# Kernel optimization log

Hardware: AMD Instinct MI355X
Metric: run time of the kernel (lower is better)

## Reference

```python
"""Two-layer hybrid decoder trunk (YOCO-style dual path), adaLN-conditioned.

Layer 0 (mixer A): pre-RMSNorm + adaLN -> short gated convolution
    y = W_out( B * conv_w3( C * (W_in x) ) ), with a causal depthwise width-3 conv,
    followed by a squared-ReLU MLP sub-layer.
Shared K/V: computed once from the residual stream after the last A layer
    (RMSNorm + adaLN shift/scale -> one combined projection that yields the K/V of
    all three NSA branches; compressed keys/values come from an MLP over
    overlapping blocks; keys get per-head RMS norm).
Layer 1 (mixer B): pre-RMSNorm + adaLN -> native sparse attention with
    compressed-block, gathered top-k selected-block and sliding-window branches,
    combined by learned sigmoid gates, then a squared-ReLU MLP sub-layer.
Every sub-layer: x <- x + gate(c) * f(rmsnorm(x) * (1 + scale(c)) + shift(c)).
No positional encoding (NoPE); everything is causal.

Inputs: x (BATCH, SEQ, D_MODEL), c (BATCH, D_MODEL), plus parameters.
Output: (BATCH, SEQ, D_MODEL).
"""
import jax, jax.numpy as jnp
from jax import lax
import numpy as np

D_MODEL = 1024
BATCH = 8
SEQ = 2048
DEPTH = 2

N_A_LAYERS = DEPTH // 2
N_B_LAYERS = DEPTH - N_A_LAYERS
CONV_WIDTH = 3
D_FF = 4 * D_MODEL
HEAD_DIM = 64
N_HEADS = D_MODEL // HEAD_DIM
N_KV_GROUPS = 4
HEADS_PER_GROUP = N_HEADS // N_KV_GROUPS
N_BRANCH = 3
CMP_BLOCK = 32
CMP_STRIDE = 16
CMP_HIDDEN = 4 * HEAD_DIM
SEL_BLOCK = 64
N_SEL = 16
WINDOW = 512
Q_BLOCK = 64
EPS = 1e-6
NEG = -1e30
BIG = 1e30


def rms_norm(x, gain):
    xf = x.astype(jnp.float32)
    y = xf * lax.rsqrt(jnp.mean(xf * xf, axis=-1, keepdims=True) + EPS)
    return (y * gain.astype(jnp.float32)).astype(x.dtype)


def modulate(h, shift, scale):
    return h * (1 + scale[:, None, :]) + shift[:, None, :]


def masked_softmax(s, mask):
    s = jnp.where(mask, s.astype(jnp.float32), NEG)
    p = jnp.where(mask, jnp.exp(s - jnp.max(s, axis=-1, keepdims=True)), 0.0)
    return p / jnp.maximum(jnp.sum(p, axis=-1, keepdims=True), 1e-30)


def short_conv_mixer(h, w_in, conv_w, w_out):
    gate_b, gate_c, u = jnp.split(h @ w_in, 3, axis=-1)
    v = gate_c * u
    v = lax.conv_general_dilated(
        v, conv_w[:, None, :], window_strides=(1,),
        padding=[(CONV_WIDTH - 1, 0)],
        dimension_numbers=("NWC", "WIO", "NWC"),
        feature_group_count=v.shape[-1])
    return (gate_b * v) @ w_out


def squared_relu_mlp(h, w1, w2):
    return jnp.square(jax.nn.relu(h @ w1)) @ w2


def n_compressed(seq):
    return (seq - CMP_BLOCK) // CMP_STRIDE + 1


def cmp_to_sel_matrix(seq):
    n_cmp, n_sel = n_compressed(seq), seq // SEL_BLOCK
    c0 = np.arange(n_cmp)[:, None] * CMP_STRIDE
    s0 = np.arange(n_sel)[None, :] * SEL_BLOCK
    ov = np.minimum(c0 + CMP_BLOCK, s0 + SEL_BLOCK) - np.maximum(c0, s0)
    return (np.clip(ov, 0, None) / CMP_BLOCK).astype(np.float32)


def shared_kv(h, w_kv, k_gain, cmp_pe, cmp_w1, cmp_w2):
    B, S, _ = h.shape
    kv = (h @ w_kv).reshape(B, S, 2 * N_BRANCH, N_KV_GROUPS, HEAD_DIM)
    kv = kv.transpose(2, 0, 3, 1, 4)
    kc_raw, vc_raw, ks, vs, kw, vw = kv[0], kv[1], kv[2], kv[3], kv[4], kv[5]
    n_cmp = n_compressed(S)
    idx = np.arange(n_cmp)[:, None] * CMP_STRIDE + np.arange(CMP_BLOCK)[None, :]

    def compress(t, pe, w1, w2):
        blk = t[:, :, idx, :] + pe
        blk = blk.reshape(B, N_KV_GROUPS, n_cmp, CMP_BLOCK * HEAD_DIM)
        return jax.nn.gelu(blk @ w1) @ w2

    kc = rms_norm(compress(kc_raw, cmp_pe[0], cmp_w1[0], cmp_w2[0]), k_gain[0])
    vc = compress(vc_raw, cmp_pe[1], cmp_w1[1], cmp_w2[1])
    ks = rms_norm(ks, k_gain[1])
    kw = rms_norm(kw, k_gain[2])
    pad = ((0, 0), (0, 0), (WINDOW, 0), (0, 0))
    return kc, vc, ks, vs, jnp.pad(kw, pad), jnp.pad(vw, pad)


def nsa_attention(h, w_qg, q_gain, w_o, kc, vc, ks, vs, kw, vw):
    B, S, _ = h.shape
    G, Hg = N_KV_GROUPS, HEADS_PER_GROUP
    qg = h @ w_qg
    q = qg[..., :N_HEADS * HEAD_DIM].reshape(B, S, N_HEADS, HEAD_DIM)
    q = rms_norm(q, q_gain) * (HEAD_DIM ** -0.5)
    q = q.reshape(B, S, G, Hg, HEAD_DIM).transpose(0, 2, 3, 1, 4)
    gates = jax.nn.sigmoid(qg[..., N_HEADS * HEAD_DIM:].astype(jnp.float32))
    gates = gates.reshape(B, S, G, Hg, N_BRANCH).transpose(0, 2, 3, 1, 4)

    n_cmp = kc.shape[2]
    n_sel = S // SEL_BLOCK
    n_top = min(N_SEL, n_sel)
    cmp_map = jnp.asarray(cmp_to_sel_matrix(S))
    cmp_end = jnp.arange(n_cmp) * CMP_STRIDE + CMP_BLOCK - 1
    sel_ids = jnp.arange(n_sel)
    b_ix = jnp.arange(B)[:, None, None, None]
    g_ix = jnp.arange(G)[None, :, None, None]

    def query_block(s0):
        qb = lax.dynamic_slice_in_dim(q, s0, Q_BLOCK, axis=3)
        gb = lax.dynamic_slice_in_dim(gates, s0, Q_BLOCK, axis=3)
        t = s0 + jnp.arange(Q_BLOCK)
        sc = jnp.einsum("bgkqd,bgnd->bgkqn", qb, kc)
        p_cmp = masked_softmax(sc, cmp_end[None, :] <= t[:, None])
        o_cmp = jnp.einsum("bgkqn,bgnd->bgkqd", p_cmp.astype(vc.dtype), vc)
        imp = jnp.einsum("bgkqn,nj->bgqj", p_cmp, cmp_map)
        cur = t[:, None] // SEL_BLOCK
        forced = (sel_ids[None] == 0) | (sel_ids[None] == cur) | (sel_ids[None] == cur - 1)
        causal = sel_ids[None] * SEL_BLOCK <= t[:, None]
        score = jnp.where(forced, BIG, jnp.where(causal, imp, NEG))
        _, top = lax.top_k(score, n_top)
        tok = (top[..., None] * SEL_BLOCK + jnp.arange(SEL_BLOCK)).reshape(
            B, G, Q_BLOCK, n_top * SEL_BLOCK)
        k_sel = ks[b_ix, g_ix, tok]
        v_sel = vs[b_ix, g_ix, tok]
        ss = jnp.einsum("bgkqd,bgqmd->bgkqm", qb, k_sel)
        p_sel = masked_softmax(ss, (tok <= t[:, None])[:, :, None])
        o_sel = jnp.einsum("bgkqm,bgqmd->bgkqd", p_sel.astype(v_sel.dtype), v_sel)
        k_win = lax.dynamic_slice_in_dim(kw, s0, WINDOW + Q_BLOCK, axis=2)
        v_win = lax.dynamic_slice_in_dim(vw, s0, WINDOW + Q_BLOCK, axis=2)
        kpos = s0 - WINDOW + jnp.arange(WINDOW + Q_BLOCK)
        wmask = ((kpos[None] <= t[:, None]) & (kpos[None] > t[:, None] - WINDOW)
                 & (kpos[None] >= 0))
        sw = jnp.einsum("bgkqd,bgnd->bgkqn", qb, k_win)
        p_win = masked_softmax(sw, wmask)
        o_win = jnp.einsum("bgkqn,bgnd->bgkqd", p_win.astype(v_win.dtype), v_win)
        o = gb[..., 0:1] * o_cmp + gb[..., 1:2] * o_sel + gb[..., 2:3] * o_win
        return o.astype(qb.dtype)

    starts = jnp.arange(S // Q_BLOCK) * Q_BLOCK
    out = lax.map(query_block, starts)
    out = out.transpose(1, 0, 4, 2, 3, 5).reshape(B, S, N_HEADS * HEAD_DIM)
    return out @ w_o


def setup_inputs(seed: int = 0) -> dict:
    key = jax.random.key(seed)
    ks = jax.random.split(key, 24)
    D, G = D_MODEL, N_KV_GROUPS
    nrm = jax.random.normal
    f32 = jnp.float32
    return {
        "x": nrm(ks[0], (BATCH, SEQ, D), f32),
        "c": nrm(ks[1], (BATCH, D), f32),
        "norm_gain": 1.0 + 0.1 * nrm(ks[2], (DEPTH, 2, D), f32),
        "w_ada": 0.5 * D ** -0.5 * nrm(ks[3], (DEPTH, D, 6 * D), f32),
        "b_ada": 0.01 * nrm(ks[4], (DEPTH, 6 * D), f32),
        "w_a_in": D ** -0.5 * nrm(ks[5], (N_A_LAYERS, D, 3 * D), f32),
        "conv_w": CONV_WIDTH ** -0.5 * nrm(ks[6], (N_A_LAYERS, CONV_WIDTH, D), f32),
        "w_a_out": D ** -0.5 * nrm(ks[7], (N_A_LAYERS, D, D), f32),
        "w_qg": D ** -0.5 * nrm(ks[8], (N_B_LAYERS, D, N_HEADS * HEAD_DIM + N_BRANCH * N_HEADS), f32),
        "q_gain": 1.0 + 0.1 * nrm(ks[9], (N_B_LAYERS, HEAD_DIM), f32),
        "w_o": (N_HEADS * HEAD_DIM) ** -0.5 * nrm(ks[10], (N_B_LAYERS, N_HEADS * HEAD_DIM, D), f32),
        "kv_norm_gain": 1.0 + 0.1 * nrm(ks[11], (D,), f32),
        "w_ada_kv": 0.5 * D ** -0.5 * nrm(ks[12], (D, 2 * D), f32),
        "b_ada_kv": 0.01 * nrm(ks[13], (2 * D,), f32),
        "w_kv": D ** -0.5 * nrm(ks[14], (D, 2 * N_BRANCH * G * HEAD_DIM), f32),
        "k_gain": 1.0 + 0.1 * nrm(ks[15], (N_BRANCH, HEAD_DIM), f32),
        "cmp_pe": 0.2 * nrm(ks[16], (2, CMP_BLOCK, HEAD_DIM), f32),
        "cmp_w1": (CMP_BLOCK * HEAD_DIM) ** -0.5 * nrm(ks[17], (2, CMP_BLOCK * HEAD_DIM, CMP_HIDDEN), f32),
        "cmp_w2": CMP_HIDDEN ** -0.5 * nrm(ks[18], (2, CMP_HIDDEN, HEAD_DIM), f32),
        "w_mlp1": D ** -0.5 * nrm(ks[19], (DEPTH, D, D_FF), f32),
        "w_mlp2": D_FF ** -0.5 * nrm(ks[20], (DEPTH, D_FF, D), f32),
    }


def reference(x, c, norm_gain, w_ada, b_ada, w_a_in, conv_w, w_a_out, w_qg, q_gain, w_o,
              kv_norm_gain, w_ada_kv, b_ada_kv, w_kv, k_gain, cmp_pe, cmp_w1, cmp_w2,
              w_mlp1, w_mlp2):
    c_act = jax.nn.silu(c)
    kvs = None
    for i in range(DEPTH):
        mod = c_act @ w_ada[i] + b_ada[i]
        sh1, sc1, g1, sh2, sc2, g2 = jnp.split(mod, 6, axis=-1)
        if i == N_A_LAYERS:
            sh_kv, sc_kv = jnp.split(c_act @ w_ada_kv + b_ada_kv, 2, axis=-1)
            h_kv = modulate(rms_norm(x, kv_norm_gain), sh_kv, sc_kv)
            kvs = shared_kv(h_kv, w_kv, k_gain, cmp_pe, cmp_w1, cmp_w2)
        h = modulate(rms_norm(x, norm_gain[i, 0]), sh1, sc1)
        if i < N_A_LAYERS:
            mix = short_conv_mixer(h, w_a_in[i], conv_w[i], w_a_out[i])
        else:
            j = i - N_A_LAYERS
            mix = nsa_attention(h, w_qg[j], q_gain[j], w_o[j], *kvs)
        x = x + g1[:, None, :] * mix
        h = modulate(rms_norm(x, norm_gain[i, 1]), sh2, sc2)
        x = x + g2[:, None, :] * squared_relu_mlp(h, w_mlp1[i], w_mlp2[i])
    return x
```

## Files before the change

kernel.hip:

```cpp
#include <hip/hip_runtime.h>
#include <cstdio>
#include <cstdint>
#include <cmath>

#ifndef MK_N_LAUNCHES
#define MK_N_LAUNCHES 1
#endif
constexpr int N_PHASES = 13;

#define LAS __attribute__((address_space(3)))
typedef unsigned short bf16_t;
typedef short bf16x8 __attribute__((ext_vector_type(8)));
typedef short s16x4 __attribute__((ext_vector_type(4)));
typedef float f32x2 __attribute__((ext_vector_type(2)));
typedef float f32x4 __attribute__((ext_vector_type(4)));
typedef float f32x16 __attribute__((ext_vector_type(16)));
typedef unsigned u32x4 __attribute__((ext_vector_type(4)));
typedef unsigned u32x2 __attribute__((ext_vector_type(2)));
typedef __bf16 bf16x2_t __attribute__((ext_vector_type(2)));

constexpr int BATCH = 8, SEQ = 2048, DM = 1024, FF = 4096, M_TOK = BATCH * SEQ;
constexpr int NKVQ = 2816;
constexpr float EPS = 1e-6f;
constexpr float QSCALE = 0.125f * 1.4426950408889634f;
// ... 118 lines not shown
            for (int b = 0; b < 2; ++b)
#pragma unroll
                for (int m = 0; m < 4; ++m)
#pragma unroll
                    for (int n = 0; n < 2; ++n) acc[a][b][m][n] = (f32x4){0.f, 0.f, 0.f, 0.f};
        cur = nxt; cA = nA; cB = nB; ++ui;
        if (wr == 1) PG8_BAR;
    }
    PG8_WAIT_V(0);
    PG8_BAR;
#undef PG8_SA
#undef PG8_SB
#undef PG8_STAGE
#undef PG8_LDA
#undef PG8_LDB
#undef PG8_MMA
#undef PG8_WAIT_V
#undef PG8_WAIT_L
#undef PG8_BAR
#undef PG8_SCHED
#undef PG8_ABASE
}

typedef f32x4 Acc[2][2][4][2];

struct EpiAin {
    static constexpr bool PERM = true;
    static constexpr bool HAS_PRE = false; struct Pre {};
    unsigned char* slab0;
    const float* conv_w;
    __device__ __forceinline__ void operator()(const Acc& acc, const Unit& u, int wr, int wc, int fr, int fq) const {
        const int rip0 = wr * 64 + fr;
        const int row0 = (u.pm & 7) * BM + rip0;
        unsigned char* slab = slab0 + (size_t)(u.pm >> 3) * SLAB;
        bf16_t* V = (bf16_t*)(slab + SO_V);
        if (u.pn < 4) {
            bf16_t* Y = (bf16_t*)(slab + SO_Y); bf16_t* GBH = (bf16_t*)(slab + SO_GB) + (size_t)(u.pm & 7) * 2 * DM;
            const int col0 = u.pn * BM + wc * 32 + 8 * fq;
#pragma unroll
            for (int bj = 0; bj < 2; ++bj) { const int cw = col0 + bj * HALF;
                f32x4 w0[2], w1[2], w2[2];
#pragma unroll
                for (int n = 0; n < 2; ++n) { w0[n] = *(const f32x4*)(conv_w + cw + 4 * n); w1[n] = *(const f32x4*)(conv_w + DM + cw + 4 * n); w2[n] = *(const f32x4*)(conv_w + 2 * DM + cw + 4 * n); }
#pragma unroll
                for (int ai = 0; ai < 2; ++ai)
#pragma unroll
                    for (int mp = 0; mp < 2; ++mp) {
                        u32x4 vr[2][3];
#pragma unroll
                        for (int mm = 0; mm < 2; ++mm) { const int rip = rip0 + ai * HALF + (2 * mp + mm) * 16; const bf16_t* vp = V + (size_t)(row0 + ai * HALF + (2 * mp + mm) * 16) * DM + cw;
#pragma unroll
                            for (int k = 0; k < 3; ++k) vr[mm][k] = (rip >= 2) ? *(const u32x4*)(vp - (size_t)k * DM) : (u32x4){0u, 0u, 0u, 0u}; }
                        asm volatile("" : "+v"(vr[0][0]), "+v"(vr[0][1]), "+v"(vr[0][2]), "+v"(vr[1][0]), "+v"(vr[1][1]), "+v"(vr[1][2]));
#pragma unroll
                        for (int mm = 0; mm < 2; ++mm) { const int m = 2 * mp + mm; const int rip = rip0 + ai * HALF + m * 16;
                            const f32x4 g0 = acc[ai][bj][m][0], g1 = acc[ai][bj][m][1];
                            u32x4 w;
                            if (rip >= 2) {
                                const u32x4 a = vr[mm][0], b1 = vr[mm][1], b2 = vr[mm][2];
                                const f32x4 v0a = (f32x4){bf_lo(a.x), bf_hi(a.x), bf_lo(a.y), bf_hi(a.y)}, v0b = (f32x4){bf_lo(a.z), bf_hi(a.z), bf_lo(a.w), bf_hi(a.w)};
                                const f32x4 v1a = (f32x4){bf_lo(b1.x), bf_hi(b1.x), bf_lo(b1.y), bf_hi(b1.y)}, v1b = (f32x4){bf_lo(b1.z), bf_hi(b1.z), bf_lo(b1.w), bf_hi(b1.w)};
                                const f32x4 v2a = (f32x4){bf_lo(b2.x), bf_hi(b2.x), bf_lo(b2.y), bf_hi(b2.y)}, v2b = (f32x4){bf_lo(b2.z), bf_hi(b2.z), bf_lo(b2.w), bf_hi(b2.w)};
                                const f32x4 ya = g0 * (w2[0] * v0a + w1[0] * v1a + w0[0] * v2a), yb = g1 * (w2[1] * v0b + w1[1] * v1b + w0[1] * v2b);
                                w.x = cvtpk(ya[0], ya[1]); w.y = cvtpk(ya[2], ya[3]); w.z = cvtpk(yb[0], yb[1]); w.w = cvtpk(yb[2], yb[3]);
                                *(u32x4*)(Y + (size_t)(row0 + ai * HALF + m * 16) * DM + cw) = w;
                            } else {
                                w.x = cvtpk(g0[0], g0[1]); w.y = cvtpk(g0[2], g0[3]); w.z = cvtpk(g1[0], g1[1]); w.w = cvtpk(g1[2], g1[3]);
                                *(u32x4*)(GBH + (size_t)rip * DM + cw) = w;
                            } } }
            }
        } else {
            const int col0 = (u.pn - 4) * HALF + wc * 32 + 8 * fq;
#pragma unroll
            for (int ai = 0; ai < 2; ++ai)
#pragma unroll
                for (int m = 0; m < 4; ++m) { bf16_t* rowp = V + (size_t)(row0 + ai * HALF + m * 16) * DM + col0;
                    const f32x4 v0 = acc[ai][0][m][0] * acc[ai][1][m][0], v1 = acc[ai][0][m][1] * acc[ai][1][m][1];
                    u32x4 w; w.x = cvtpk(v0[0], v0[1]); w.y = cvtpk(v0[2], v0[3]); w.z = cvtpk(v1[0], v1[1]); w.w = cvtpk(v1[2], v1[3]);
                    *(u32x4*)rowp = w; }
        }
    }
};

constexpr int RB_F32 = 2, RB_NA2 = 2, RB_NA1 = 4, RB_NA0 = 8;
template <int NA, int INM, int OUTM> struct EpiRes {
    static constexpr bool PERM = true;
    const void* xin; void* xout; const float* gate; int gate_stride;
    const float* gain0; const float* sc0; int sc0_stride; bf16_t* A0;
    const float* gain1; const float* sc1; int sc1_stride; bf16_t* A1;
    float* sumsq;
    const float* gain_in; const float* sc_in; int sc_in_stride;
    __device__ __forceinline__ void operator()(const Acc& acc, const Unit& u, int wr, int wc, int fr, int fq) const {
        constexpr bool IN16 = INM != 0;
        constexpr int RB = !IN16 ? RB_F32 : (NA >= 2 ? RB_NA2 : (NA == 1 ? RB_NA1 : RB_NA0));
        const int b = u.pm >> 3;
        const int row0 = u.pm * BM + wr * 64 + fr, col0 = u.pn * BM + wc * 32 + 8 * fq;
        const size_t tbase = (size_t)u.pm * BM * DM + (size_t)u.pn * BM;
        const unsigned loff = (unsigned)((wr * 64 + fr) * DM + wc * 32 + 8 * fq);
        f32x4 gv[2][2], a0[2][2], a1[2][2], ia[2][2];
#pragma unroll
        for (int h = 0; h < 8 / RB; ++h) {
            f32x4 xr[IN16 ? 1 : RB][2][2]; u32x4 xh[IN16 ? RB : 1][2];
#pragma unroll
            for (int qq = 0; qq < RB; ++qq)
#pragma unroll
                for (int bj = 0; bj < 2; ++bj) { const int q = h * RB + qq; const size_t o = tbase + (size_t)(((q >> 2) * HALF + (q & 3) * 16) * DM + bj * HALF);
                    if constexpr (IN16) xh[qq][bj] = __builtin_nontemporal_load((const u32x4*)(((const bf16_t*)xin + o) + loff));
                    else { xr[qq][bj][0] = __builtin_nontemporal_load((const f32x4*)(((const float*)xin + o) + loff)); xr[qq][bj][1] = __builtin_nontemporal_load((const f32x4*)(((const float*)xin + o + 4) + loff)); } }
            if (h == 0) {
#pragma unroll
                for (int bj = 0; bj < 2; ++bj)
#pragma unroll
                    for (int n = 0; n < 2; ++n) { const int c = col0 + bj * HALF + 4 * n;
                        gv[bj][n] = *(const f32x4*)(gate + (size_t)b * gate_stride + c);
                        if (NA >= 1) a0[bj][n] = *(const f32x4*)(gain0 + c) * (*(const f32x4*)(sc0 + (size_t)b * sc0_stride + c) + 1.0f);
                        if (NA >= 2) a1[bj][n] = *(const f32x4*)(gain1 + c) * (*(const f32x4*)(sc1 + (size_t)b * sc1_stride + c) + 1.0f);
                        if (INM == 2) { const f32x4 t = *(const f32x4*)(gain_in + c) * (*(const f32x4*)(sc_in + (size_t)b * sc_in_stride + c) + 1.0f); ia[bj][n] = (f32x4){1.0f / t[0], 1.0f / t[1], 1.0f / t[2], 1.0f / t[3]}; } }
            }
#pragma unroll
            for (int qq = 0; qq < RB; ++qq)
#pragma unroll
                for (int bj = 0; bj < 2; ++bj) {
                    if constexpr (IN16) asm volatile("" : "+v"(xh[qq][bj]));
                    else asm volatile("" : "+v"(xr[qq][bj][0]), "+v"(xr[qq][bj][1])); }
#pragma unroll
            for (int qq = 0; qq < RB; ++qq) { const int q = h * RB + qq, ai = q >> 2, m = q & 3; const int row = row0 + ai * HALF + m * 16; const size_t off = tbase + (size_t)((ai * HALF + m * 16) * DM); float ss = 0.f;
#pragma unroll
                for (int bj = 0; bj < 2; ++bj) { const size_t o = off + bj * HALF;
                    f32x4 x0, x1;
                    if constexpr (IN16) { const u32x4 w = xh[qq][bj]; x0 = (f32x4){bf_lo(w.x), bf_hi(w.x), bf_lo(w.y), bf_hi(w.y)}; x1 = (f32x4){bf_lo(w.z), bf_hi(w.z), bf_lo(w.w), bf_hi(w.w)}; }
                    else { x0 = xr[qq][bj][0]; x1 = xr[qq][bj][1]; }
                    if (INM == 2) { x0 = x0 * ia[bj][0]; x1 = x1 * ia[bj][1]; }
                    x0 = x0 + gv[bj][0] * acc[ai][bj][m][0]; x1 = x1 + gv[bj][1] * acc[ai][bj][m][1];
                    if (OUTM == 0) { *(f32x4*)(((float*)xout + o) + loff) = x0; *(f32x4*)(((float*)xout + o + 4) + loff) = x1; }
                    if (NA >= 1) { ss += ((x0[0] * x0[0] + x0[1] * x0[1]) + (x0[2] * x0[2] + x0[3] * x0[3])) + ((x1[0] * x1[0] + x1[1] * x1[1]) + (x1[2] * x1[2] + x1[3] * x1[3]));
                        const f32x4 t0 = x0 * a0[bj][0], t1 = x1 * a0[bj][1]; u32x4 w; w.x = cvtpk(t0[0], t0[1]); w.y = cvtpk(t0[2], t0[3]); w.z = cvtpk(t1[0], t1[1]); w.w = cvtpk(t1[2], t1[3]); *(u32x4*)((A0 + o) + loff) = w; }
                    if (NA >= 2) { const f32x4 t0 = x0 * a1[bj][0], t1 = x1 * a1[bj][1]; u32x4 w; w.x = cvtpk(t0[0], t0[1]); w.y = cvtpk(t0[2], t0[3]); w.z = cvtpk(t1[0], t1[1]); w.w = cvtpk(t1[2], t1[3]); *(u32x4*)((A1 + o) + loff) = w; } }
                if (NA >= 1) { ss += __shfl_xor(ss, 16); ss += __shfl_xor(ss, 32); if (fq == 0) unsafeAtomicAdd(sumsq + row, ss); } }
        }
    }
};

struct EpiMlp1 {
    static constexpr bool PERM = true;
    bf16_t* H; const float* bias; const float* sumsq;
    __device__ __forceinline__ void operator()(const Acc& acc, const Unit& u, int wr, int wc, int fr, int fq) const {
        const int b = u.pm >> 3;
        const int row0 = u.pm * BM + wr * 64 + fr, col0 = u.pn * BM + wc * 32 + 8 * fq;
        f32x4 bv[2][2];
#pragma unroll
        for (int bj = 0; bj < 2; ++bj)
#pragma unroll
            for (int n = 0; n < 2; ++n) bv[bj][n] = *(const f32x4*)(bias + (size_t)b * FF + col0 + bj * HALF + 4 * n);
        float ssv[8];
#pragma unroll
        for (int q = 0; q < 8; ++q) ssv[q] = sumsq[row0 + (q >> 2) * HALF + (q & 3) * 16];
        asm volatile("" : "+v"(ssv[0]), "+v"(ssv[1]), "+v"(ssv[2]), "+v"(ssv[3]), "+v"(ssv[4]), "+v"(ssv[5]), "+v"(ssv[6]), "+v"(ssv[7]));
#pragma unroll
        for (int ai = 0; ai < 2; ++ai)
#pragma unroll
            for (int m = 0; m < 4; ++m) { const int row = row0 + ai * HALF + m * 16; const float rs = rsqrtf(ssv[ai * 4 + m] * (1.0f / DM) + EPS);
                bf16_t* rowp = H + (size_t)row * FF + col0;
#pragma unroll
                for (int bj = 0; bj < 2; ++bj) { f32x4 v0 = acc[ai][bj][m][0] * rs + bv[bj][0], v1 = acc[ai][bj][m][1] * rs + bv[bj][1];
#pragma unroll
                    for (int e = 0; e < 4; ++e) { const float r0 = fmaxf(v0[e], 0.f), r1 = fmaxf(v1[e], 0.f); v0[e] = r0 * r0; v1[e] = r1 * r1; }
                    u32x4 w; w.x = cvtpk(v0[0], v0[1]); w.y = cvtpk(v0[2], v0[3]); w.z = cvtpk(v1[0], v1[1]); w.w = cvtpk(v1[2], v1[3]);
                    *(u32x4*)(rowp + bj * HALF) = w; } }
    }
};

struct EpiKVQ {
    static constexpr bool PERM = true;
    unsigned char* slab0; const float* bias; const float* sumsq; const float* k_gain; const float* q_gain;
    __device__ __forceinline__ void operator()(const Acc& acc, const Unit& u, int wr, int wc, int fr, int fq) const {
        const int b = u.pm >> 3, pn = u.pn;
        const int row0 = u.pm * BM + wr * 64 + fr;
        unsigned char* slab = slab0 + (size_t)b * SLAB;
        bf16_t* KV = (bf16_t*)(slab + SO_KV); bf16_t* Q = (bf16_t*)(slab + SO_Q); float* gates = (float*)(slab + SO_GATES);
        f32x4 bv[2][2];
#pragma unroll
        for (int bj = 0; bj < 2; ++bj)
#pragma unroll
            for (int n = 0; n < 2; ++n) bv[bj][n] = *(const f32x4*)(bias + (size_t)b * NKVQ + pn * BM + bj * HALF + wc * 32 + 8 * fq + 4 * n);
        float ssv[8];
#pragma unroll
        for (int q = 0; q < 8; ++q) ssv[q] = sumsq[row0 + (q >> 2) * HALF + (q & 3) * 16];
        asm volatile("" : "+v"(ssv[0]), "+v"(ssv[1]), "+v"(ssv[2]), "+v"(ssv[3]), "+v"(ssv[4]), "+v"(ssv[5]), "+v"(ssv[6]), "+v"(ssv[7]));
        if (pn == 10) {
            if (wc < 2) {
#pragma unroll
                for (int ai = 0; ai < 2; ++ai)
#pragma unroll
                    for (int m = 0; m < 4; ++m) { const int row = row0 + ai * HALF + m * 16; const float rs = rsqrtf(ssv[ai * 4 + m] * (1.0f / DM) + EPS);
#pragma unroll
                        for (int n = 0; n < 2; ++n) { const int c = wc * 32 + 8 * fq + 4 * n;
                            if (c < 48) { const f32x4 v = acc[ai][0][m][n] * rs + bv[0][n]; f32x4 o;
#pragma unroll
                                for (int e = 0; e < 4; ++e) o[e] = 1.0f / (1.0f + __expf(-v[e]));
                                *(f32x4*)(gates + (size_t)(row & (SEQ - 1)) * 48 + c) = o; } } }
            }
            return;
        }
        const bool is_q = pn >= 6;
        const bool do_norm = is_q || pn == 2 || pn == 4;
        f32x4 gn[2][2];
        { const float* gp = is_q ? q_gain : (k_gain + (pn == 2 ? 64 : 128)); const float sc = is_q ? QSCALE : 1.0f;
#pragma unroll
          for (int bj = 0; bj < 2; ++bj)
#pragma unroll
              for (int n = 0; n < 2; ++n) gn[bj][n] = do_norm ? *(const f32x4*)(gp + 32 * bj + 8 * fq + 4 * n) * sc : (f32x4){1.f, 1.f, 1.f, 1.f}; }
#pragma unroll
        for (int ai = 0; ai < 2; ++ai)
#pragma unroll
            for (int m = 0; m < 4; ++m) { const int row = row0 + ai * HALF + m * 16; const float rs = rsqrtf(ssv[ai * 4 + m] * (1.0f / DM) + EPS);
                f32x4 v[2][2]; float ss = 0.f;
#pragma unroll
                for (int bj = 0; bj < 2; ++bj)
#pragma unroll
                    for (int n = 0; n < 2; ++n) { v[bj][n] = acc[ai][bj][m][n] * rs + bv[bj][n]; const f32x4 t = v[bj][n]; ss += (t[0] * t[0] + t[1] * t[1]) + (t[2] * t[2] + t[3] * t[3]); }
                float hs = 1.0f;
                if (do_norm) { ss += __shfl_xor(ss, 16); ss += __shfl_xor(ss, 32); hs = rsqrtf(ss * (1.0f / 64.0f) + EPS); }
// ... 756 lines not shown
        float gb[8], v0[8], v1[8], v2[8], y[8];
        unpack8(*(const u32x4*)(GBH + (size_t)rr * DM + cc), gb);
        unpack8(*(const u32x4*)(V + (size_t)srow * DM + cc), v0);
        if (srow >= 1) unpack8(*(const u32x4*)(V + (size_t)(srow - 1) * DM + cc), v1); else {
#pragma unroll
            for (int e = 0; e < 8; ++e) v1[e] = 0.f; }
        if (srow >= 2) unpack8(*(const u32x4*)(V + (size_t)(srow - 2) * DM + cc), v2); else {
#pragma unroll
            for (int e = 0; e < 8; ++e) v2[e] = 0.f; }
#pragma unroll
        for (int e = 0; e < 8; ++e) y[e] = gb[e] * (a.conv_w[2 * DM + cc + e] * v0[e] + a.conv_w[DM + cc + e] * v1[e] + a.conv_w[cc + e] * v2[e]);
        u32x4 w; w.x = cvtpk(y[0], y[1]); w.y = cvtpk(y[2], y[3]); w.z = cvtpk(y[4], y[5]); w.w = cvtpk(y[6], y[7]);
        *(u32x4*)(Y + (size_t)srow * DM + cc) = w;
    }
}

__global__ void __launch_bounds__(NWAVES * 64, 2) yoco_fwd(Args args) {
    extern __shared__ __attribute__((aligned(16))) unsigned char lds_raw[];
    LAS unsigned char* lds = (LAS unsigned char*)lds_raw;
    const int tid = threadIdx.x, lane = tid & 63, wave = __builtin_amdgcn_readfirstlane(tid >> 6);
    const int G = gridDim.x, bx = blockIdx.x;
    int vcu = (G % 8 == 0) ? (bx % 8) * (G / 8) + bx / 8 : bx;
    int cid = bx;
    const int gw = vcu * NWAVES + wave, NGW = G * NWAVES;
    unsigned char* ws = args.ws;
    const int lo = args.ph_lo, hi = args.ph_hi;
    volatile LAS unsigned* MISC = (volatile LAS unsigned*)(lds + LDS_BYTES - 256);
    if (tid < 8) MISC[tid] = 0u;
    __syncthreads();
    XcdBarrier bar; bar.bar = (unsigned*)(ws + WS_BAR); bar.x = 0; bar.st = MISC;
    if (hi - lo > 1) bar = xcd_barrier_post((unsigned*)(ws + WS_BAR), MISC);
#define IN(k) (lo <= (k) && (k) < hi)
#define SEAM(k) do { if (IN(k) && IN((k) + 1)) xcd_barrier(bar); } while (0)
#define LSEAM(k) do { if (IN(k) && IN((k) + 1)) { if (local_ok) xcd_local_barrier(bar); else xcd_barrier(bar); } } while (0)
    bool local_ok = false;
    float* MOD0 = (float*)(ws + WS_MOD0); float* MOD1 = (float*)(ws + WS_MOD1); float* MODKV = (float*)(ws + WS_MODKV);
    float* SS1 = (float*)(ws + WS_SS1); float* SS2 = (float*)(ws + WS_SS2); float* SS3 = (float*)(ws + WS_SS3);
    bf16_t* A1 = (bf16_t*)(ws + WS_A1); bf16_t* A2 = (bf16_t*)(ws + WS_A2);
    bf16_t* HB = (bf16_t*)(ws + WS_H);

    if (IN(0)) {
        p0_mods(args, lds, vcu, G);
        LAS float* scr = (LAS float*)(lds + wave * 16384);
        for (int it = gw; it < TI_TOTAL; it += NGW) p0_item(args, it, scr, lane);
    }
    SEAM(0);
    if (IN(1)) {
        for (int m = gw; m < M_TOK / 2; m += NGW) p1_norm_row2(args, 2 * m, lane);
        for (int it = gw; it < (2 * FF + NKVQ) / 16 + 512; it += NGW) {
            const int n = it * 16;
            if (n < FF) p1_bias_task((const bf16_t*)(ws + WS_WM1), n, MOD0 + 3072, 6144, (float*)(ws + WS_BM1L0), FF, lane);
            else if (n < 2 * FF) p1_bias_task((const bf16_t*)(ws + WS_WM1) + (size_t)FF * DM, n - FF, MOD1 + 3072, 6144, (float*)(ws + WS_BM1L1), FF, lane);
            else if (n < 2 * FF + 1536) p1_bias_task((const bf16_t*)(ws + WS_WKVQ), n - 2 * FF, MODKV, 2048, (float*)(ws + WS_BKVQ), NKVQ, lane);
            else if (n < 2 * FF + NKVQ) p1_bias_task((const bf16_t*)(ws + WS_WKVQ), n - 2 * FF, MOD1, 6144, (float*)(ws + WS_BKVQ), NKVQ, lane);
            else p1_pebias(args, it - (2 * FF + NKVQ) / 16, lane);
        }
    }
    SEAM(1);
    if (hi - lo > 1 && lo <= 1) {
        local_ok = MISC[3] != 0u;
        if (local_ok) { const int x = (int)MISC[4], rk = (int)MISC[2]; vcu = x * 32 + rk; cid = rk * 8 + x; }
    }
    if (IN(2)) {
        pg8::Gemm g{A2, A2, 1 << 30, (const bf16_t*)(ws + WS_WAIN), M_TOK, 3072, DM, (size_t)SEQ * DM * 2}; pg8::StaticOrder S; S.init_ain(G, cid);
        pg8::EpiAin E{ws + WS_R, args.conv_w};
        pg8::gemm_phase(lds, g, S, E);
    }
    LSEAM(2);
    if (IN(4)) {
        pg8::Gemm g{(const bf16_t*)(ws + WS_R + SO_Y), (const bf16_t*)(ws + WS_R + SO_Y), 1 << 30, (const bf16_t*)(ws + WS_WAOUT), M_TOK, DM, DM, SLAB}; pg8::StaticOrder S; S.init(M_TOK, DM, G, cid);
        { pg8::Unit fu; for (int i = 0; S.next(i, fu); ++i) p4_fixup(args, fu.pm); asm volatile("s_waitcnt vmcnt(0)" ::: "memory"); __syncthreads(); }
        pg8::EpiRes<1, 0, 2> E{args.x, nullptr, MOD0 + 2048, 6144, args.norm_gain + 1024, MOD0 + 4096, 6144, A1, nullptr, nullptr, 0, nullptr, SS1, nullptr, nullptr, 0};
        pg8::gemm_phase(lds, g, S, E);
    }
    LSEAM(4);
    if (IN(5)) {
        pg8::Gemm g{A1, A1, 1 << 30, (const bf16_t*)(ws + WS_WM1), M_TOK, FF, DM, (size_t)SEQ * DM * 2}; pg8::StaticOrder S; S.init(M_TOK, FF, G, cid);
        pg8::EpiMlp1 E{HB, (const float*)(ws + WS_BM1L0), SS1};
        pg8::gemm_phase(lds, g, S, E);
    }
    LSEAM(5);
    if (IN(6)) {
        pg8::Gemm g{HB, HB, 1 << 30, (const bf16_t*)(ws + WS_WM2), M_TOK, DM, FF, (size_t)SEQ * FF * 2}; pg8::StaticOrder S; S.init(M_TOK, DM, G, cid);
        pg8::EpiRes<2, 2, 2> E{A1, nullptr, MOD0 + 5120, 6144, args.kv_norm_gain, MODKV + 1024, 2048, A1, args.norm_gain + 2048, MOD1 + 1024, 6144, A2, SS2, args.norm_gain + 1024, MOD0 + 4096, 6144};
        pg8::gemm_phase(lds, g, S, E);
    }
    LSEAM(6);
    if (IN(7)) {
        pg8::Gemm g{A1, A2, 6, (const bf16_t*)(ws + WS_WKVQ), M_TOK, NKVQ, DM, (size_t)SEQ * DM * 2}; pg8::StaticOrder S; S.init(M_TOK, NKVQ, G, cid);
        pg8::EpiKVQ E{ws + WS_R, (const float*)(ws + WS_BKVQ), SS2, args.k_gain, args.q_gain};
        pg8::gemm_phase(lds, g, S, E);
    }
    LSEAM(7);
    if (IN(8)) { for (int v = vcu; v < 256; v += G) { const int rk = v & 31; p8_unit(args, ((rk >> 4) << 7) | ((((v >> 5) << 2) | ((rk >> 2) & 3)) << 2) | (rk & 3), lds); } __syncthreads(); }
    LSEAM(8);
    if (IN(9)) {
        for (int v = vcu; v < 256; v += G) { const int bgp = v >> 3, s = v & 7;
            for (int i = 0; i < 4; ++i) { const int qb = (i == 0) ? s : (i == 1) ? 15 - s : (i == 2) ? 16 + s : 31 - s;
                att::attn_unit(bgp >> 2, bgp & 3, qb, ws + WS_R + (size_t)(bgp >> 2) * SLAB, lds); } }
    }
    LSEAM(9);
    if (IN(10)) {
        pg8::Gemm g{(const bf16_t*)(ws + WS_R + SO_O), (const bf16_t*)(ws + WS_R + SO_O), 1 << 30, (const bf16_t*)(ws + WS_WO), M_TOK, DM, DM, SLAB}; pg8::StaticOrder S; S.init(M_TOK, DM, G, cid);
        pg8::EpiRes<1, 2, 2> E{A2, nullptr, MOD1 + 2048, 6144, args.norm_gain + 3072, MOD1 + 4096, 6144, A1, nullptr, nullptr, 0, nullptr, SS3, args.norm_gain + 2048, MOD1 + 1024, 6144};
        pg8::gemm_phase(lds, g, S, E);
    }
    LSEAM(10);
    if (IN(11)) {
        pg8::Gemm g{A1, A1, 1 << 30, (const bf16_t*)(ws + WS_WM1) + (size_t)FF * DM, M_TOK, FF, DM, (size_t)SEQ * DM * 2}; pg8::StaticOrder S; S.init(M_TOK, FF, G, cid);
        pg8::EpiMlp1 E{HB, (const float*)(ws + WS_BM1L1), SS3};
        pg8::gemm_phase(lds, g, S, E);
    }
    LSEAM(11);
    if (IN(12)) {
        pg8::Gemm g{HB, HB, 1 << 30, (const bf16_t*)(ws + WS_WM2) + (size_t)DM * FF, M_TOK, DM, FF, (size_t)SEQ * FF * 2}; pg8::StaticOrder S; S.init(M_TOK, DM, G, cid);
        pg8::EpiRes<0, 2, 0> E{A1, args.out, MOD1 + 5120, 6144, nullptr, nullptr, 0, nullptr, nullptr, nullptr, 0, nullptr, nullptr, args.norm_gain + 3072, MOD1 + 4096, 6144};
        pg8::gemm_phase(lds, g, S, E);
    }
#undef IN
#undef SEAM
}

extern "C" void kernel_launch(void* const* d_in, const int* in_sizes, int n_in, void* d_out, int out_size, void* d_ws, size_t ws_size, hipStream_t stream) {
    static int grid = 0;
    if (grid == 0) {
        if (n_in != 21 || in_sizes[0] != M_TOK * DM || out_size != M_TOK * DM || ws_size < WS_END) { fprintf(stderr, "kernel_launch: unexpected shapes (n_in %d, in0 %d, out %d, ws %zu); nothing launched\n", n_in, n_in > 0 ? in_sizes[0] : -1, out_size, ws_size); grid = -1; return; }
        int dev = 0, cus = 0, per_cu = 0;
        if (hipGetDevice(&dev) != hipSuccess || hipDeviceGetAttribute(&cus, hipDeviceAttributeMultiprocessorCount, dev) != hipSuccess) { grid = -1; return; }
        if (hipFuncSetAttribute((const void*)yoco_fwd, hipFuncAttributeMaxDynamicSharedMemorySize, LDS_BYTES) != hipSuccess) { fprintf(stderr, "kernel_launch: hipFuncSetAttribute failed\n"); grid = -1; return; }
        if (hipOccupancyMaxActiveBlocksPerMultiprocessor(&per_cu, (const void*)yoco_fwd, NWAVES * 64, LDS_BYTES) != hipSuccess || per_cu < 1) { fprintf(stderr, "kernel_launch: occupancy query says %d blocks per CU\n", per_cu); per_cu = 1; }
        (void)hipGetLastError();
        grid = cus;
        if (grid != 256) { fprintf(stderr, "kernel_launch: this build deals the w_a_in tiles to exactly 256 workgroups (device has %d CUs); nothing launched\n", cus); grid = -1; return; }
    }
    if (grid < 0) return;
    (void)hipMemsetAsync((char*)d_ws + WS_ZERO, 0, ZERO_BYTES, stream);
    Args a{};
    a.x = (const float*)d_in[0]; a.c = (const float*)d_in[1]; a.norm_gain = (const float*)d_in[2]; a.w_ada = (const float*)d_in[3]; a.b_ada = (const float*)d_in[4];
    a.w_a_in = (const float*)d_in[5]; a.conv_w = (const float*)d_in[6]; a.w_a_out = (const float*)d_in[7]; a.w_qg = (const float*)d_in[8]; a.q_gain = (const float*)d_in[9];
    a.w_o = (const float*)d_in[10]; a.kv_norm_gain = (const float*)d_in[11]; a.w_ada_kv = (const float*)d_in[12]; a.b_ada_kv = (const float*)d_in[13]; a.w_kv = (const float*)d_in[14];
    a.k_gain = (const float*)d_in[15]; a.cmp_pe = (const float*)d_in[16]; a.cmp_w1 = (const float*)d_in[17]; a.cmp_w2 = (const float*)d_in[18]; a.w_mlp1 = (const float*)d_in[19]; a.w_mlp2 = (const float*)d_in[20];
    a.out = (float*)d_out; a.ws = (unsigned char*)d_ws;
#if MK_N_LAUNCHES == 1
    a.ph_lo = 0; a.ph_hi = N_PHASES;
    void* kargs[] = {&a};
    hipError_t e = hipLaunchCooperativeKernel((const void*)yoco_fwd, dim3(grid), dim3(NWAVES * 64), kargs, LDS_BYTES, stream);
    if (e != hipSuccess) fprintf(stderr, "kernel_launch: cooperative launch failed: %s (grid %d)\n", hipGetErrorString(e), grid);
#else
    for (int p = 0; p < N_PHASES; ++p) { a.ph_lo = p; a.ph_hi = p + 1; hipLaunchKernelGGL(yoco_fwd, dim3(grid), dim3(NWAVES * 64), LDS_BYTES, stream, a); }
#endif
}
```

Baseline: 979.2 us.

## Stage bf16 residual tile through LDS via global_load_lds in residual epilogue

After: 971.6 us. Within noise of the previous version (-0.8%).

```diff
diff --git a/kernel.hip b/kernel.hip
--- a/kernel.hip
+++ b/kernel.hip
@@ -224,7 +224,7 @@
     }
 };
 
-constexpr int RB_F32 = 2, RB_NA2 = 2, RB_NA1 = 4, RB_NA0 = 8;
+constexpr int RB_F32 = 1, RB_NA2 = 1, RB_NA1 = 2, RB_NA0 = 4;
 template <int NA, int INM, int OUTM> struct EpiRes {
     static constexpr bool PERM = true;
     const void* xin; void* xout; const float* gate; int gate_stride;
@@ -232,46 +232,65 @@
     const float* gain1; const float* sc1; int sc1_stride; bf16_t* A1;
     float* sumsq;
     const float* gain_in; const float* sc_in; int sc_in_stride;
+    LAS unsigned char* lds = nullptr;
     __device__ __forceinline__ void operator()(const Acc& acc, const Unit& u, int wr, int wc, int fr, int fq) const {
         constexpr bool IN16 = INM != 0;
         constexpr int RB = !IN16 ? RB_F32 : (NA >= 2 ? RB_NA2 : (NA == 1 ? RB_NA1 : RB_NA0));
+        constexpr int NB = 8 / RB;
         const int b = u.pm >> 3;
         const int row0 = u.pm * BM + wr * 64 + fr, col0 = u.pn * BM + wc * 32 + 8 * fq;
         const size_t tbase = (size_t)u.pm * BM * DM + (size_t)u.pn * BM;
         const unsigned loff = (unsigned)((wr * 64 + fr) * DM + wc * 32 + 8 * fq);
         f32x4 gv[2][2], a0[2][2], a1[2][2], ia[2][2];
-#pragma unroll
-        for (int h = 0; h < 8 / RB; ++h) {
-            f32x4 xr[IN16 ? 1 : RB][2][2]; u32x4 xh[IN16 ? RB : 1][2];
-#pragma unroll
-            for (int qq = 0; qq < RB; ++qq)
-#pragma unroll
-                for (int bj = 0; bj < 2; ++bj) { const int q = h * RB + qq; const size_t o = tbase + (size_t)(((q >> 2) * HALF + (q & 3) * 16) * DM + bj * HALF);
-                    if constexpr (IN16) xh[qq][bj] = __builtin_nontemporal_load((const u32x4*)(((const bf16_t*)xin + o) + loff));
-                    else { xr[qq][bj][0] = __builtin_nontemporal_load((const f32x4*)(((const float*)xin + o) + loff)); xr[qq][bj][1] = __builtin_nontemporal_load((const f32x4*)(((const float*)xin + o + 4) + loff)); } }
-            if (h == 0) {
-#pragma unroll
-                for (int bj = 0; bj < 2; ++bj)
-#pragma unroll
-                    for (int n = 0; n < 2; ++n) { const int c = col0 + bj * HALF + 4 * n;
-                        gv[bj][n] = *(const f32x4*)(gate + (size_t)b * gate_stride + c);
-                        if (NA >= 1) a0[bj][n] = *(const f32x4*)(gain0 + c) * (*(const f32x4*)(sc0 + (size_t)b * sc0_stride + c) + 1.0f);
-                        if (NA >= 2) a1[bj][n] = *(const f32x4*)(gain1 + c) * (*(const f32x4*)(sc1 + (size_t)b * sc1_stride + c) + 1.0f);
-                        if (INM == 2) { const f32x4 t = *(const f32x4*)(gain_in + c) * (*(const f32x4*)(sc_in + (size_t)b * sc_in_stride + c) + 1.0f); ia[bj][n] = (f32x4){1.0f / t[0], 1.0f / t[1], 1.0f / t[2], 1.0f / t[3]}; } }
+        f32x4 xr[2][IN16 ? 1 : RB][2][2]; u32x4 xh[2][IN16 ? RB : 1][2];
+#define EPR_ISSUE(h_) do { _Pragma("unroll") for (int qq = 0; qq < RB; ++qq) _Pragma("unroll") for (int bj = 0; bj < 2; ++bj) { const int q = (h_) * RB + qq; \
+            const size_t o = tbase + (size_t)(((q >> 2) * HALF + (q & 3) * 16) * DM + bj * HALF); \
+            if constexpr (IN16) xh[(h_) & 1][qq][bj] = __builtin_nontemporal_load((const u32x4*)(((const bf16_t*)xin + o) + loff)); \
+            else { xr[(h_) & 1][qq][bj][0] = __builtin_nontemporal_load((const f32x4*)(((const float*)xin + o) + loff)); xr[(h_) & 1][qq][bj][1] = __builtin_nontemporal_load((const f32x4*)(((const float*)xin + o + 4) + loff)); } } } while (0)
+        if constexpr (IN16) {
+            asm volatile("s_waitcnt vmcnt(0)\n\ts_barrier" ::: "memory");
+            const int lane_ = threadIdx.x & 63, wid_ = __builtin_amdgcn_readfirstlane(threadIdx.x >> 6);
+            const bf16_t* gsrc = (const bf16_t*)xin + tbase + (size_t)(32 * wid_) * DM;
+            const int rl_ = lane_ >> 5, cp_ = lane_ & 31;
+            unsigned vo_[4];
+#pragma unroll
+            for (int k = 0; k < 4; ++k) vo_[k] = (unsigned)(rl_ * DM + ((cp_ ^ (((2 * k + rl_) & 7) << 2)) << 3));
+#pragma unroll
+            for (int i = 0; i < 16; ++i)
+                __builtin_amdgcn_global_load_lds((const unsigned*)((gsrc + (size_t)(2 * i) * DM) + vo_[i & 3]), (LAS unsigned*)(lds + (32 * wid_ + 2 * i) * 512), 16, 0, 0);
+        } else EPR_ISSUE(0);
+#pragma unroll
+        for (int bj = 0; bj < 2; ++bj)
+#pragma unroll
+            for (int n = 0; n < 2; ++n) { const int c = col0 + bj * HALF + 4 * n;
+                gv[bj][n] = *(const f32x4*)(gate + (size_t)b * gate_stride + c);
+                if (NA >= 1) a0[bj][n] = *(const f32x4*)(gain0 + c) * (*(const f32x4*)(sc0 + (size_t)b * sc0_stride + c) + 1.0f);
+                if (NA >= 2) a1[bj][n] = *(const f32x4*)(gain1 + c) * (*(const f32x4*)(sc1 + (size_t)b * sc1_stride + c) + 1.0f);
+                if (INM == 2) { const f32x4 t = *(const f32x4*)(gain_in + c) * (*(const f32x4*)(sc_in + (size_t)b * sc_in_stride + c) + 1.0f); ia[bj][n] = (f32x4){1.0f / t[0], 1.0f / t[1], 1.0f / t[2], 1.0f / t[3]}; } }
+        if constexpr (IN16) asm volatile("s_waitcnt vmcnt(0)\n\ts_barrier" ::: "memory");
+        const LAS unsigned char* ldr = lds + (wr * 64 + fr) * 512;
+        const int lsw = (fr & 7) << 2;
+#pragma unroll
+        for (int h = 0; h < NB; ++h) {
+            if constexpr (!IN16) {
+                if (h + 1 < NB) EPR_ISSUE(h + 1);
+#pragma unroll
+                for (int qq = 0; qq < RB; ++qq)
+#pragma unroll
+                    for (int bj = 0; bj < 2; ++bj) asm volatile("" : "+v"(xr[h & 1][qq][bj][0]), "+v"(xr[h & 1][qq][bj][1]));
+            } else {
+#pragma unroll
+                for (int qq = 0; qq < RB; ++qq)
+#pragma unroll
+                    for (int bj = 0; bj < 2; ++bj) { const int q = h * RB + qq; xh[h & 1][qq][bj] = *(const LAS u32x4*)(ldr + ((q >> 2) * HALF + (q & 3) * 16) * 512 + (((16 * bj + 4 * wc + fq) ^ lsw) << 4)); }
             }
-#pragma unroll
-            for (int qq = 0; qq < RB; ++qq)
-#pragma unroll
-                for (int bj = 0; bj < 2; ++bj) {
-                    if constexpr (IN16) asm volatile("" : "+v"(xh[qq][bj]));
-                    else asm volatile("" : "+v"(xr[qq][bj][0]), "+v"(xr[qq][bj][1])); }
 #pragma unroll
             for (int qq = 0; qq < RB; ++qq) { const int q = h * RB + qq, ai = q >> 2, m = q & 3; const int row = row0 + ai * HALF + m * 16; const size_t off = tbase + (size_t)((ai * HALF + m * 16) * DM); float ss = 0.f;
 #pragma unroll
                 for (int bj = 0; bj < 2; ++bj) { const size_t o = off + bj * HALF;
                     f32x4 x0, x1;
-                    if constexpr (IN16) { const u32x4 w = xh[qq][bj]; x0 = (f32x4){bf_lo(w.x), bf_hi(w.x), bf_lo(w.y), bf_hi(w.y)}; x1 = (f32x4){bf_lo(w.z), bf_hi(w.z), bf_lo(w.w), bf_hi(w.w)}; }
-                    else { x0 = xr[qq][bj][0]; x1 = xr[qq][bj][1]; }
+                    if constexpr (IN16) { const u32x4 w = xh[h & 1][qq][bj]; x0 = (f32x4){bf_lo(w.x), bf_hi(w.x), bf_lo(w.y), bf_hi(w.y)}; x1 = (f32x4){bf_lo(w.z), bf_hi(w.z), bf_lo(w.w), bf_hi(w.w)}; }
+                    else { x0 = xr[h & 1][qq][bj][0]; x1 = xr[h & 1][qq][bj][1]; }
                     if (INM == 2) { x0 = x0 * ia[bj][0]; x1 = x1 * ia[bj][1]; }
                     x0 = x0 + gv[bj][0] * acc[ai][bj][m][0]; x1 = x1 + gv[bj][1] * acc[ai][bj][m][1];
                     if (OUTM == 0) { *(f32x4*)(((float*)xout + o) + loff) = x0; *(f32x4*)(((float*)xout + o + 4) + loff) = x1; }
@@ -280,6 +299,7 @@
                     if (NA >= 2) { const f32x4 t0 = x0 * a1[bj][0], t1 = x1 * a1[bj][1]; u32x4 w; w.x = cvtpk(t0[0], t0[1]); w.y = cvtpk(t0[2], t0[3]); w.z = cvtpk(t1[0], t1[1]); w.w = cvtpk(t1[2], t1[3]); *(u32x4*)((A1 + o) + loff) = w; } }
                 if (NA >= 1) { ss += __shfl_xor(ss, 16); ss += __shfl_xor(ss, 32); if (fq == 0) unsafeAtomicAdd(sumsq + row, ss); } }
         }
+#undef EPR_ISSUE
     }
 };
 
@@ -1202,7 +1222,7 @@
     LSEAM(5);
     if (IN(6)) {
         pg8::Gemm g{HB, HB, 1 << 30, (const bf16_t*)(ws + WS_WM2), M_TOK, DM, FF, (size_t)SEQ * FF * 2}; pg8::StaticOrder S; S.init(M_TOK, DM, G, cid);
-        pg8::EpiRes<2, 2, 2> E{A1, nullptr, MOD0 + 5120, 6144, args.kv_norm_gain, MODKV + 1024, 2048, A1, args.norm_gain + 2048, MOD1 + 1024, 6144, A2, SS2, args.norm_gain + 1024, MOD0 + 4096, 6144};
+        pg8::EpiRes<2, 2, 2> E{A1, nullptr, MOD0 + 5120, 6144, args.kv_norm_gain, MODKV + 1024, 2048, A1, args.norm_gain + 2048, MOD1 + 1024, 6144, A2, SS2, args.norm_gain + 1024, MOD0 + 4096, 6144, lds};
         pg8::gemm_phase(lds, g, S, E);
     }
     LSEAM(6);
@@ -1222,7 +1242,7 @@
     LSEAM(9);
     if (IN(10)) {
         pg8::Gemm g{(const bf16_t*)(ws + WS_R + SO_O), (const bf16_t*)(ws + WS_R + SO_O), 1 << 30, (const bf16_t*)(ws + WS_WO), M_TOK, DM, DM, SLAB}; pg8::StaticOrder S; S.init(M_TOK, DM, G, cid);
-        pg8::EpiRes<1, 2, 2> E{A2, nullptr, MOD1 + 2048, 6144, args.norm_gain + 3072, MOD1 + 4096, 6144, A1, nullptr, nullptr, 0, nullptr, SS3, args.norm_gain + 2048, MOD1 + 1024, 6144};
+        pg8::EpiRes<1, 2, 2> E{A2, nullptr, MOD1 + 2048, 6144, args.norm_gain + 3072, MOD1 + 4096, 6144, A1, nullptr, nullptr, 0, nullptr, SS3, args.norm_gain + 2048, MOD1 + 1024, 6144, lds};
         pg8::gemm_phase(lds, g, S, E);
     }
     LSEAM(10);
@@ -1234,7 +1254,7 @@
     LSEAM(11);
     if (IN(12)) {
         pg8::Gemm g{HB, HB, 1 << 30, (const bf16_t*)(ws + WS_WM2) + (size_t)DM * FF, M_TOK, DM, FF, (size_t)SEQ * FF * 2}; pg8::StaticOrder S; S.init(M_TOK, DM, G, cid);
-        pg8::EpiRes<0, 2, 0> E{A1, args.out, MOD1 + 5120, 6144, nullptr, nullptr, 0, nullptr, nullptr, nullptr, 0, nullptr, nullptr, args.norm_gain + 3072, MOD1 + 4096, 6144};
+        pg8::EpiRes<0, 2, 0> E{A1, args.out, MOD1 + 5120, 6144, nullptr, nullptr, 0, nullptr, nullptr, nullptr, 0, nullptr, nullptr, args.norm_gain + 3072, MOD1 + 4096, 6144, lds};
         pg8::gemm_phase(lds, g, S, E);
     }
 #undef IN
```
